# Kernel tuning notes

Measured on AMD Instinct MI355X. Metric: run time of the kernel, lower is better.

## Reference

```python
"""Hybrid autoregressive decoder layer with parallel head groups (Hymba-style integration).

Each layer is two adaLN-modulated, post-normalised (DeepNorm) residual sub-layers:
  1) token mixing: one combined input projection whose columns are partitioned among
     head group A = DeepSeek sparse attention (lightning indexer, causal top-k key selection,
        gathered multi-query attention with T5 relative-position bias), and
     head group B = multi-head latent attention (low-rank q and kv, decoupled rotary key);
     group outputs are concatenated over heads and mapped by one output projection;
  2) channel mixing: gated MLP with a causal depthwise width-3 convolution on the gate
     branch between the up-projection and the SiLU.
  x <- LayerNorm(alpha * x + (1 + gate(c)) * sublayer(x * (1 + scale(c)) + shift(c)))
Inputs: x (B,S,D) f32, c (B,D) f32, positions (B,S) int32, per-layer weights stacked on a
leading DEPTH axis, rel_bias (32, A_HEADS) shared by all layers.
Output: (B,S,D).
"""
import math
import jax
import jax.numpy as jnp
from jax import lax
import numpy as np

D_MODEL = 4096
BATCH = 4
SEQ = 2048
DEPTH = 1

A_HEAD_DIM = 128
A_HEADS = D_MODEL // (2 * A_HEAD_DIM)
IDX_HEADS = 32
IDX_HEAD_DIM = 128
IDX_ROPE_DIM = 64
TOPK_MAX = 256
V_HEAD_DIM = 128
B_HEADS = D_MODEL // (2 * V_HEAD_DIM)
Q_LORA_RANK = 1024
KV_LORA_RANK = 512
QK_NOPE_DIM = 128
QK_ROPE_DIM = 64
D_FF = 11008
CONV_WIDTH = 3
REL_BUCKETS = 32
REL_MAX_DIST = 128
ROPE_THETA = 10000.0
Q_BLOCK = 128
LN_EPS = 1e-5
RMS_EPS = 1e-6
NEG_INF = -1e30
DEEPNORM_ALPHA = (2 * DEPTH) ** 0.25
DEEPNORM_BETA = (8 * DEPTH) ** -0.25
MIX_WIDTH = A_HEADS * A_HEAD_DIM + B_HEADS * V_HEAD_DIM
IN_SPLITS = (A_HEADS * A_HEAD_DIM, A_HEAD_DIM, A_HEAD_DIM,
             IDX_HEADS * IDX_HEAD_DIM, IDX_HEAD_DIM, IDX_HEADS,
             Q_LORA_RANK, KV_LORA_RANK, QK_ROPE_DIM)
IN_WIDTH = sum(IN_SPLITS)
SPLIT_POINTS = [int(v) for v in np.cumsum(IN_SPLITS)[:-1]]


def layer_norm(x, g, b):
    xf = x.astype(jnp.float32)
    mu = jnp.mean(xf, axis=-1, keepdims=True)
    var = jnp.mean(jnp.square(xf - mu), axis=-1, keepdims=True)
    y = (xf - mu) * lax.rsqrt(var + LN_EPS)
    return (y * g.astype(jnp.float32) + b.astype(jnp.float32)).astype(x.dtype)


def rms_norm(x, g):
    xf = x.astype(jnp.float32)
    y = xf * lax.rsqrt(jnp.mean(jnp.square(xf), axis=-1, keepdims=True) + RMS_EPS)
    return (y * g.astype(jnp.float32)).astype(x.dtype)


def rope(x, pos):
    half = x.shape[-1] // 2
    freqs = ROPE_THETA ** (-jnp.arange(half, dtype=jnp.float32) / half)
    ang = pos.astype(jnp.float32)[:, :, None] * freqs
    cos = jnp.cos(ang)[:, :, None, :].astype(x.dtype)
    sin = jnp.sin(ang)[:, :, None, :].astype(x.dtype)
    x1, x2 = x[..., :half], x[..., half:]
    return jnp.concatenate([x1 * cos - x2 * sin, x1 * sin + x2 * cos], axis=-1)


def rel_bucket(rel):
    n = jnp.maximum(rel, 0)
    max_exact = REL_BUCKETS // 2
    nf = jnp.maximum(n, 1).astype(jnp.float32)
    large = max_exact + (jnp.log(nf / max_exact) / math.log(REL_MAX_DIST / max_exact)
                         * (REL_BUCKETS - max_exact)).astype(jnp.int32)
    large = jnp.minimum(large, REL_BUCKETS - 1)
    return jnp.where(n < max_exact, n, large)


def dsa_attention(q, k, v, iq, ik, iw, pos, rel_bias):
    B_, S = q.shape[0], q.shape[1]
    topk = min(TOPK_MAX, S // 4)
    nope = IDX_HEAD_DIM - IDX_ROPE_DIM
    iq = jnp.concatenate([iq[..., :nope], rope(iq[..., nope:], pos)], axis=-1)
    ik_h = ik[:, :, None, :]
    ik = jnp.concatenate([ik_h[..., :nope], rope(ik_h[..., nope:], pos)], axis=-1)[:, :, 0, :]
    iw = iw * (IDX_HEADS ** -0.5)
    idx_scale = IDX_HEAD_DIM ** -0.5
    att_scale = A_HEAD_DIM ** -0.5
    key_idx = jnp.arange(S)
    gather = jax.vmap(lambda arr, ii: arr[ii])

    def block(i):
        t0 = i * Q_BLOCK
        qb = lax.dynamic_slice_in_dim(q, t0, Q_BLOCK, axis=1)
        iqb = lax.dynamic_slice_in_dim(iq, t0, Q_BLOCK, axis=1)
        iwb = lax.dynamic_slice_in_dim(iw, t0, Q_BLOCK, axis=1)
        posb = lax.dynamic_slice_in_dim(pos, t0, Q_BLOCK, axis=1)
        tq = t0 + jnp.arange(Q_BLOCK)
        causal = key_idx[None, :] <= tq[:, None]
        dots = jnp.einsum('bthd,bsd->bths', iqb, ik, preferred_element_type=jnp.float32) * idx_scale
        score = jnp.einsum('bths,bth->bts', jax.nn.relu(dots), iwb.astype(jnp.float32))
        score = jnp.where(causal[None], score, NEG_INF)
        _, sel = lax.top_k(score, topk)
        valid = sel <= tq[None, :, None]
        k_sel = gather(k, sel)
        v_sel = gather(v, sel)
        pos_sel = gather(pos, sel)
        bias = rel_bias[rel_bucket(posb[:, :, None] - pos_sel)]
        logits = jnp.einsum('bthd,btkd->bhtk', qb, k_sel, preferred_element_type=jnp.float32) * att_scale
        logits = logits + jnp.transpose(bias, (0, 3, 1, 2)).astype(jnp.float32)
        logits = jnp.where(valid[:, None], logits, NEG_INF)
        p = jax.nn.softmax(logits, axis=-1).astype(v.dtype)
        return jnp.einsum('bhtk,btkd->bthd', p, v_sel)

    out = lax.map(block, jnp.arange(S // Q_BLOCK))
    return jnp.moveaxis(out, 0, 1).reshape(B_, S, A_HEADS * A_HEAD_DIM)


def mla_attention(q_lat, kv_lat, k_rope, pos, q_norm_g, w_uq, kv_norm_g, w_ukv):
    B_, S = q_lat.shape[0], q_lat.shape[1]
    q = (rms_norm(q_lat, q_norm_g) @ w_uq).reshape(B_, S, B_HEADS, QK_NOPE_DIM + QK_ROPE_DIM)
    q = jnp.concatenate([q[..., :QK_NOPE_DIM], rope(q[..., QK_NOPE_DIM:], pos)], axis=-1)
    kv = (rms_norm(kv_lat, kv_norm_g) @ w_ukv).reshape(B_, S, B_HEADS, QK_NOPE_DIM + V_HEAD_DIM)
    k_r = jnp.broadcast_to(rope(k_rope[:, :, None, :], pos), (B_, S, B_HEADS, QK_ROPE_DIM))
    k = jnp.concatenate([kv[..., :QK_NOPE_DIM], k_r], axis=-1)
    v = kv[..., QK_NOPE_DIM:]
    scale = (QK_NOPE_DIM + QK_ROPE_DIM) ** -0.5
    key_idx = jnp.arange(S)

    def block(i):
        t0 = i * Q_BLOCK
        qb = lax.dynamic_slice_in_dim(q, t0, Q_BLOCK, axis=1)
        tq = t0 + jnp.arange(Q_BLOCK)
        logits = jnp.einsum('bthd,bshd->bhts', qb, k, preferred_element_type=jnp.float32) * scale
        logits = jnp.where((key_idx[None, :] <= tq[:, None])[None, None], logits, NEG_INF)
        p = jax.nn.softmax(logits, axis=-1).astype(v.dtype)
        return jnp.einsum('bhts,bshd->bthd', p, v)

    out = lax.map(block, jnp.arange(S // Q_BLOCK))
    return jnp.moveaxis(out, 0, 1).reshape(B_, S, B_HEADS * V_HEAD_DIM)


def causal_dwconv(h, w, b):
    S = h.shape[1]
    hp = jnp.pad(h, ((0, 0), (CONV_WIDTH - 1, 0), (0, 0)))
    out = b
    for j in range(CONV_WIDTH):
        out = out + w[j] * hp[:, j:j + S]
    return out


def conv_glu_ffn(u, w_gate, w_up, conv_w, conv_b, w_down):
    g = causal_dwconv(u @ w_gate, conv_w, conv_b)
    return (jax.nn.silu(g) * (u @ w_up)) @ w_down


def setup_inputs(seed: int = 0) -> dict:
    key = jax.random.key(seed)
    ks = jax.random.split(key, 24)
    f32 = jnp.float32
    L = DEPTH

    def nrm(k, shape, scale):
        return jax.random.normal(k, shape, f32) * scale

    x = nrm(ks[0], (BATCH, SEQ, D_MODEL), 1.0)
    c = nrm(ks[1], (BATCH, D_MODEL), 1.0)
    positions = (jax.random.randint(ks[2], (BATCH, 1), 0, 1024, dtype=jnp.int32)
                 + jnp.arange(SEQ, dtype=jnp.int32)[None, :])
    w_ada = nrm(ks[3], (L, D_MODEL, 6 * D_MODEL), 0.1 * D_MODEL ** -0.5)
    b_ada = nrm(ks[4], (L, 6 * D_MODEL), 0.01)
    col_scale = np.ones((IN_WIDTH,), np.float32)
    v_off = IN_SPLITS[0] + IN_SPLITS[1]
    col_scale[v_off:v_off + A_HEAD_DIM] = DEEPNORM_BETA
    w_in = nrm(ks[5], (L, D_MODEL, IN_WIDTH), D_MODEL ** -0.5) * jnp.asarray(col_scale)
    rel_bias = nrm(ks[6], (REL_BUCKETS, A_HEADS), 0.5)
    q_norm_g = 1.0 + nrm(ks[7], (L, Q_LORA_RANK), 0.02)
    w_uq = nrm(ks[8], (L, Q_LORA_RANK, B_HEADS * (QK_NOPE_DIM + QK_ROPE_DIM)), Q_LORA_RANK ** -0.5)
    kv_norm_g = 1.0 + nrm(ks[9], (L, KV_LORA_RANK), 0.02)
    w_uk = nrm(ks[10], (L, KV_LORA_RANK, B_HEADS, QK_NOPE_DIM), KV_LORA_RANK ** -0.5)
    w_uv = nrm(ks[11], (L, KV_LORA_RANK, B_HEADS, V_HEAD_DIM), DEEPNORM_BETA * KV_LORA_RANK ** -0.5)
    w_ukv = jnp.concatenate([w_uk, w_uv], axis=-1).reshape(L, KV_LORA_RANK, B_HEADS * (QK_NOPE_DIM + V_HEAD_DIM))
    w_o = nrm(ks[12], (L, MIX_WIDTH, D_MODEL), DEEPNORM_BETA * MIX_WIDTH ** -0.5)
    ln1_g = 1.0 + nrm(ks[13], (L, D_MODEL), 0.02)
    ln1_b = nrm(ks[14], (L, D_MODEL), 0.02)
    w_gate = nrm(ks[15], (L, D_MODEL, D_FF), D_MODEL ** -0.5)
    w_up = nrm(ks[16], (L, D_MODEL, D_FF), DEEPNORM_BETA * D_MODEL ** -0.5)
    conv_w = nrm(ks[17], (L, CONV_WIDTH, D_FF), CONV_WIDTH ** -0.5)
    conv_b = nrm(ks[18], (L, D_FF), 0.02)
    w_down = nrm(ks[19], (L, D_FF, D_MODEL), DEEPNORM_BETA * D_FF ** -0.5)
    ln2_g = 1.0 + nrm(ks[20], (L, D_MODEL), 0.02)
    ln2_b = nrm(ks[21], (L, D_MODEL), 0.02)
    return {'x': x, 'c': c, 'positions': positions, 'w_ada': w_ada, 'b_ada': b_ada,
            'w_in': w_in, 'rel_bias': rel_bias, 'q_norm_g': q_norm_g, 'w_uq': w_uq,
            'kv_norm_g': kv_norm_g, 'w_ukv': w_ukv, 'w_o': w_o, 'ln1_g': ln1_g, 'ln1_b': ln1_b,
            'w_gate': w_gate, 'w_up': w_up, 'conv_w': conv_w, 'conv_b': conv_b,
            'w_down': w_down, 'ln2_g': ln2_g, 'ln2_b': ln2_b}


def reference(x, c, positions, w_ada, b_ada, w_in, rel_bias, q_norm_g, w_uq, kv_norm_g, w_ukv,
              w_o, ln1_g, ln1_b, w_gate, w_up, conv_w, conv_b, w_down, ln2_g, ln2_b):
    B_, S = x.shape[0], x.shape[1]
    c_act = jax.nn.silu(c)
    for l in range(DEPTH):
        mod = (c_act @ w_ada[l] + b_ada[l])[:, None, :]
        sh_a, sc_a, g_a, sh_f, sc_f, g_f = jnp.split(mod, 6, axis=-1)
        u = x * (1 + sc_a) + sh_a
        a_q, a_k, a_v, i_q, i_k, i_w, b_ql, b_kvl, b_kr = jnp.split(u @ w_in[l], SPLIT_POINTS, axis=-1)
        y_a = dsa_attention(a_q.reshape(B_, S, A_HEADS, A_HEAD_DIM), a_k, a_v,
                            i_q.reshape(B_, S, IDX_HEADS, IDX_HEAD_DIM), i_k, i_w,
                            positions, rel_bias)
        y_b = mla_attention(b_ql, b_kvl, b_kr, positions, q_norm_g[l], w_uq[l], kv_norm_g[l], w_ukv[l])
        mix = jnp.concatenate([y_a, y_b], axis=-1) @ w_o[l]
        x = layer_norm(DEEPNORM_ALPHA * x + (1 + g_a) * mix, ln1_g[l], ln1_b[l])
        u = x * (1 + sc_f) + sh_f
        y = conv_glu_ffn(u, w_gate[l], w_up[l], conv_w[l], conv_b[l], w_down[l])
        x = layer_norm(DEEPNORM_ALPHA * x + (1 + g_f) * y, ln2_g[l], ln2_b[l])
    return x
```

## Files before the change

kernel.hip:

```cpp
#include <hip/hip_runtime.h>
#include <cstdio>
#include <cstdint>

namespace pg8 {
#define PG8_LAS __attribute__((address_space(3)))
typedef unsigned short bf16_t;
typedef short bf16x8 __attribute__((ext_vector_type(8)));
typedef float f32x4 __attribute__((ext_vector_type(4)));
typedef unsigned u32x4 __attribute__((ext_vector_type(4)));
constexpr int BM = 256, BK = 64, HALF = 128, HTB = HALF * BK * 2  , STAGE_BYTES = 8 * HTB, NXCD = 8, WGM = 8;

__host__ __device__ __forceinline__ int lds_byte(int r, int c) { const int st = (r >> 4) * 2 + (c >> 5), rr = r & 15, cc = c & 31, ob = rr * 64 + cc * 2; return st * 1024 + (ob ^ (((ob >> 9) & 1) << 5)); }
__host__ __device__ __forceinline__ void stage_rc(int b, int& R, int& C) { const int st = b / 1024, sb = b % 1024, swz = sb ^ (((sb >> 9) & 1) << 5); R = (st >> 1) * 16 + swz / 64; C = (st & 1) * 32 + (swz % 64) / 2; }
__host__ __device__ __forceinline__ int perm32(int rho) { const int n = rho >> 4, i = rho & 15; return 8 * (i >> 2) + 4 * n + (i & 3); }

struct Unit { int pm, pn; };
struct Gemm { const bf16_t* A; const bf16_t* Bt; int lda, K; };
typedef int i32x4 __attribute__((ext_vector_type(4)));
typedef int i32x8 __attribute__((ext_vector_type(8)));
__device__ __forceinline__ i32x8 cat8(bf16x8 lo, bf16x8 hi) { return __builtin_shufflevector(__builtin_bit_cast(i32x4, lo), __builtin_bit_cast(i32x4, hi), 0, 1, 2, 3, 4, 5, 6, 7); }

struct StaticOrder {
    int nM, nN, nwg, G, c;
    __host__ __device__ void init(int M, int N, int G_, int c_) { nM = M / BM; nN = N / BM; nwg = nM * nN; G = G_; c = c_; }
// ... 67 lines not shown
                }
                if (kind == 1 || kind == 2) {
                    ss += __shfl_xor(ss, 16); ss += __shfl_xor(ss, 32);
                    if (fq == 0) { if (kind == 1) RSQQ[(size_t)row * 16 + (pn - 26) * 4 + wc] = ss; else RSQK[(size_t)row * 8 + (pn - 30) * 4 + wc] = ss; }
                }
            }
    }
};

template <bool ISQ> struct EpiUp {
    static constexpr bool PERM = true, AFTER_DRAIN = false;
    bf16_t* O; int ldc; const float* RSQ; const float* ROPE;
    __device__ __forceinline__ void operator()(const f32x4 (&acc)[2][2][4][2], const Unit& u, int wr, int wc, int fr, int fq) const {
        const int row0 = u.pm * BM + wr * 64 + fr, col0 = u.pn * BM + wc * 32 + 8 * fq, i0 = 16 * (wc & 1) + 4 * fq;
#pragma unroll
        for (int ai = 0; ai < 2; ++ai)
#pragma unroll
            for (int m = 0; m < 4; ++m) {
                const int row = row0 + ai * HALF + m * 16; float rs;
                if (ISQ) { const f32x4* p = (const f32x4*)(RSQ + (size_t)row * 16); const f32x4 a = p[0], b = p[1], c = p[2], d = p[3];
                    const float s = ((a[0] + a[1]) + (a[2] + a[3])) + ((b[0] + b[1]) + (b[2] + b[3])) + ((c[0] + c[1]) + (c[2] + c[3])) + ((d[0] + d[1]) + (d[2] + d[3]));
                    rs = (0.07216878364870322f * 1.4426950408889634f / 32.0f) / sqrtf(s * (1.0f / 1024.0f) + 1e-6f); }
                else { const f32x4* p = (const f32x4*)(RSQ + (size_t)row * 8); const f32x4 a = p[0], b = p[1];
                    const float s = ((a[0] + a[1]) + (a[2] + a[3])) + ((b[0] + b[1]) + (b[2] + b[3]));
                    rs = (1.0f / 16.0f) / sqrtf(s * (1.0f / 512.0f) + 1e-6f); }
#pragma unroll
                for (int bj = 0; bj < 2; ++bj) {
                    f32x4 v0 = acc[ai][bj][m][0] * rs, v1 = acc[ai][bj][m][1] * rs;
                    if (ISQ) { if ((4 * u.pn + 2 * bj + (wc >> 1)) % 3 == 2) rope8(v0, v1, ROPE + ((size_t)row * 32 + i0) * 2); }
                    *(u32x4*)(O + (size_t)row * ldc + col0 + bj * HALF) = pack8(v0, v1);
                }
            }
    }
};

struct EpiVT {
    static constexpr bool PERM = true, AFTER_DRAIN = false;
    bf16_t* O; const float* RSQ;
    __device__ __forceinline__ void operator()(const f32x4 (&acc)[2][2][4][2], const Unit& u, int wr, int wc, int fr, int fq) const {
        const int row0 = u.pm * BM + wr * 64 + fr, col0 = u.pn * BM + wc * 32 + 8 * fq;
        f32x4 rs[2][2];
#pragma unroll
        for (int bj = 0; bj < 2; ++bj)
#pragma unroll
            for (int e = 0; e < 8; ++e) { const f32x4* p = (const f32x4*)(RSQ + (size_t)(col0 + bj * HALF + e) * 8); const f32x4 a = p[0], b = p[1];
                const float s = ((a[0] + a[1]) + (a[2] + a[3])) + ((b[0] + b[1]) + (b[2] + b[3]));
                rs[bj][e >> 2][e & 3] = (1.0f / 16.0f) / sqrtf(s * (1.0f / 512.0f) + 1e-6f); }
#pragma unroll
        for (int ai = 0; ai < 2; ++ai)
#pragma unroll
            for (int m = 0; m < 4; ++m) { bf16_t* rowp = O + (size_t)(row0 + ai * HALF + m * 16) * 8192 + col0;
#pragma unroll
                for (int bj = 0; bj < 2; ++bj) *(u32x4*)(rowp + bj * HALF) = pack8(acc[ai][bj][m][0] * rs[bj][0], acc[ai][bj][m][1] * rs[bj][1]); }
    }
};

template <bool LNR, int ASH> struct EpiZ {
    static constexpr bool PERM = false, AFTER_DRAIN = false;
    const float* R; float* Z; const float* gate;
    static constexpr float alpha = 1.189207115002721f, ascale = 1.0f / (float)(1 << ASH);
    const float* RS; const float* LG; const float* LB;
    __device__ __forceinline__ void operator()(const f32x4 (&acc)[2][2][4][2], const Unit& u, int wr, int wc, int fr, int fq) const {
        const int row0 = u.pm * BM + wr * 64 + fr, col0 = u.pn * BM + wc * 32 + 4 * fq;
        const float* gp = gate + (size_t)((u.pm * BM) >> 11) * 24576 + col0;
#pragma unroll
        for (int bj = 0; bj < 2; ++bj)
#pragma unroll
            for (int n = 0; n < 2; ++n) {
                const f32x4 gv = (*(const f32x4*)(gp + bj * HALF + 16 * n) + 1.0f) * ascale; f32x4 lg = gv, lb = gv;
                if (LNR) { lg = *(const f32x4*)(LG + col0 + bj * HALF + 16 * n) * alpha; lb = *(const f32x4*)(LB + col0 + bj * HALF + 16 * n) * alpha; }
#pragma unroll
                for (int ai = 0; ai < 2; ++ai)
#pragma unroll
                    for (int m = 0; m < 4; ++m) { const int row = row0 + ai * HALF + m * 16; const size_t ro = (size_t)row * 4096 + col0 + bj * HALF + 16 * n;
                        const f32x4 r = *(const f32x4*)(R + ro); f32x4 res;
                        if (LNR) { typedef float f32x2 __attribute__((ext_vector_type(2))); const f32x2 ms = *(const f32x2*)(RS + 2 * (size_t)row); res = (r - ms.x) * ms.y * lg + lb; } else res = r * alpha;
                        *(f32x4*)(Z + ro) = res + gv * acc[ai][bj][m][n]; } }
    }
};

template <class Epi, class Sched, bool ALIGN_EPI = false, bool SP2 = false, bool FP8 = false>
__device__ __forceinline__ void gemm_phase(PG8_LAS unsigned char* lds, const Gemm g, const Sched& S, const Epi& E) {
    const int tid = threadIdx.x, wid = __builtin_amdgcn_readfirstlane(tid >> 6), lane = tid & 63, wr = wid >> 2, wc = wid & 3, fr = lane & 15, fq = lane >> 4;
    const int K = g.K, nt = K / BK, lda = g.lda;
    unsigned voffA[2], voffB[2];
#pragma unroll
    for (int i = 0; i < 2; ++i) { int R, C; stage_rc(tid * 16 + i * 8192, R, C); const int Rb = Epi::PERM ? ((R & ~31) + perm32(R & 31)) : R;
        voffA[i] = (unsigned)(R * lda + C) * 2u; voffB[i] = (unsigned)(Rb * K + C) * 2u; }
    const size_t kstep = (size_t)(BK * 2);
    const size_t hstep = (size_t)HALF * K * 2, hstepA = (size_t)HALF * lda * 2;
    const size_t tstep = 2 * hstep, tstepA = 2 * hstepA;
    const unsigned ldsw = (unsigned)wid * 1024u;
    const int aoff = lds_byte(wr * 64 + fr, fq * 8), boff = lds_byte(wc * 32 + fr, fq * 8);
#define PG8_SA(b, h) (((b) * 2 + (h)) * HTB)
#define PG8_SB(b, h) ((4 + (b) * 2 + (h)) * HTB)
#define PG8_STAGE(bufoff, gbase, voff) do { _Pragma("unroll") for (int _i = 0; _i < 2; ++_i) \
        __builtin_amdgcn_global_load_lds((const unsigned*)((const char*)(gbase) + (voff)[_i]), (PG8_LAS unsigned*)(lds + (bufoff) + ldsw + _i * 8192), 16, 0, 0); } while (0)
#define PG8_LDA(dst, b, h) do { if constexpr (FP8) { _Pragma("unroll") for (int m = 0; m < 4; ++m) dst##8[m] = __builtin_shufflevector(*(const PG8_LAS i32x4*)(lds + PG8_SA(b, h) + aoff + m * 2048), *(const PG8_LAS i32x4*)(lds + PG8_SA(b, h) + aoff + m * 2048 + 1024), 0, 1, 2, 3, 4, 5, 6, 7); } \
        else { _Pragma("unroll") for (int m = 0; m < 4; ++m) _Pragma("unroll") for (int k = 0; k < 2; ++k) dst[m][k] = *(const PG8_LAS bf16x8*)(lds + PG8_SA(b, h) + aoff + m * 2048 + k * 1024); } } while (0)
#define PG8_LDB(dst, b, h) do { if constexpr (FP8) { _Pragma("unroll") for (int n = 0; n < 2; ++n) dst##8[n] = __builtin_shufflevector(*(const PG8_LAS i32x4*)(lds + PG8_SB(b, h) + boff + n * 2048), *(const PG8_LAS i32x4*)(lds + PG8_SB(b, h) + boff + n * 2048 + 1024), 0, 1, 2, 3, 4, 5, 6, 7); } \
        else { _Pragma("unroll") for (int n = 0; n < 2; ++n) _Pragma("unroll") for (int k = 0; k < 2; ++k) dst[n][k] = *(const PG8_LAS bf16x8*)(lds + PG8_SB(b, h) + boff + n * 2048 + k * 1024); } } while (0)
#define PG8_MMA(ai, bj, At, Bt) do { __builtin_amdgcn_s_setprio(1); \
        if constexpr (FP8) { _Pragma("unroll") for (int m = 0; m < 4; ++m) _Pragma("unroll") for (int n = 0; n < 2; ++n) \
            asm volatile("v_mfma_f32_16x16x128_f8f6f4 %0, %1, %2, %0" : "+v"(acc[ai][bj][m][n]) : "v"(Bt##8[n]), "v"(At##8[m])); } \
        else { _Pragma("unroll") for (int m = 0; m < 4; ++m) _Pragma("unroll") for (int n = 0; n < 2; ++n) _Pragma("unroll") for (int k = 0; k < 2; ++k) \
            acc[ai][bj][m][n] = __builtin_amdgcn_mfma_f32_16x16x32_bf16(Bt[n][k], At[m][k], acc[ai][bj][m][n], 0, 0, 0); } \
// ... 63 lines not shown
            PG8_LDA(At, 1, 1); PG8_STAGE(PG8_SA(1, 0), a3, voffA);
            PG8_BAR; PG8_WAIT_L(0); PG8_MMA(1, 0, At, B0); PG8_BAR; PG8_SCHED;
            PG8_STAGE(PG8_SB(1, 1), b3 + hstep, voffB);
            PG8_WAIT_V(6); PG8_BAR; PG8_MMA(1, 1, At, B1); PG8_BAR;
            }
        }
        if constexpr (ALIGN_EPI) { if (wr == 0) PG8_BAR; }
        if constexpr (!Epi::AFTER_DRAIN) { E(acc, cur, wr, wc, fr, fq); S.done(cur); }
        if (!has_next) break;
#pragma unroll
        for (int a = 0; a < 2; ++a)
#pragma unroll
            for (int b = 0; b < 2; ++b)
#pragma unroll
                for (int m = 0; m < 4; ++m)
#pragma unroll
                    for (int n = 0; n < 2; ++n) acc[a][b][m][n] = (f32x4){0.f, 0.f, 0.f, 0.f};
        cur = nxt; cA = nA; cB = nB; ++ui;
        if constexpr (ALIGN_EPI) { if (wr == 1) PG8_BAR; }
    }
    PG8_WAIT_V(0);
    if constexpr (!ALIGN_EPI) { if (wr == 0) PG8_BAR; }
    PG8_BAR;
    if constexpr (Epi::AFTER_DRAIN) { E.fused(acc, cur, wr, wc, fr, fq, lds, wid, lane); S.done(cur); }
#undef PG8_SA
#undef PG8_SB
#undef PG8_STAGE
#undef PG8_LDA
#undef PG8_LDB
#undef PG8_MMA
#undef PG8_WAIT_V
#undef PG8_WAIT_L
#undef PG8_BAR
#undef PG8_SCHED
}
}
constexpr int NWAVES = 8;
constexpr int BATCH = 4, SEQ = 2048, D = 4096, M = BATCH * SEQ, FF = 11008, NIN = 8192  , NGU = 2 * FF;
constexpr int N_PHASES = 11;
#ifndef DSA_NAIVE
#define DSA_NAIVE 0
#endif
#ifndef MK_ONE_LAUNCH
#define MK_ONE_LAUNCH 1
#endif
constexpr float LN_EPS = 1e-5f, ALPHA = 1.189207115002721f;

constexpr size_t MiB = 1u << 20;
constexpr size_t WS_CTL = 0, CTL_ZERO_BYTES = 1 * MiB;
constexpr size_t WS_MOD = 1 * MiB, WS_ROPE = 2 * MiB, WS_RSQQ = 4 * MiB, WS_RSQK = 4 * MiB + 512 * 1024, WS_IW = 5 * MiB, WS_VTA = 6 * MiB, WS_RS1 = 4 * MiB + 768 * 1024  ;
constexpr size_t WS_WIN = 8 * MiB  , WS_WINB = 24 * MiB  , WS_WUQ = 72 * MiB, WS_WUKV = 78 * MiB, WS_WO = 82 * MiB, WS_WGU = 114 * MiB, WS_WD = 286 * MiB;
constexpr size_t WS_U = 372 * MiB, WS_AQ = 436 * MiB, WS_AKV = 468 * MiB, WS_IQ = 472 * MiB, WS_IKX = 536 * MiB, WS_QL = 540 * MiB, WS_KVL = 556 * MiB;
constexpr size_t WS_QB = 564 * MiB, WS_KV = 612 * MiB, WS_KN = 612 * MiB, WS_VT = 644 * MiB, WS_SC = 676 * MiB, WS_MIX = 740 * MiB, WS_Z1 = 804 * MiB, WS_X1 = 932 * MiB;
constexpr size_t WS_GU = 436 * MiB  , WS_H = 1060 * MiB, WS_U8 = 1232 * MiB  , WS_END = 1264 * MiB;
static_assert(WS_GU + (size_t)M * NGU * 2 <= WS_X1, "GU overlay");
constexpr int CW_TMO = 0, CW_CODE = 1, CW_BAR = 4096;

constexpr int RING_OFF = 0, RING_BYTES = 131072;
constexpr int LDSCTL_OFF = 135168, MISC_OFF = LDSCTL_OFF + 320;
constexpr int LDS_BYTES = 147456;

#define GAS __attribute__((address_space(1)))
#define LAS __attribute__((address_space(3)))
typedef unsigned short bf16;
typedef unsigned v4u __attribute__((ext_vector_type(4)));
typedef unsigned v2u __attribute__((ext_vector_type(2)));
typedef float f32x4 __attribute__((ext_vector_type(4)));
typedef float f32x2 __attribute__((ext_vector_type(2)));
typedef GAS unsigned gu32;
#define RLX_AGENT __ATOMIC_RELAXED, __HIP_MEMORY_SCOPE_AGENT
#define LDS_WAIT() asm volatile("s_waitcnt lgkmcnt(0)" ::: "memory")
#define VM_WAIT() asm volatile("s_waitcnt vmcnt(0)" ::: "memory")
__device__ __forceinline__ unsigned f2bf(float f) { unsigned u = __builtin_bit_cast(unsigned, f); return (u + 0x7fffu + ((u >> 16) & 1u)) >> 16; }
__device__ __forceinline__ unsigned pk2(float lo, float hi) { return f2bf(lo) | (f2bf(hi) << 16); }
__device__ __forceinline__ float bflo(unsigned w) { return __builtin_bit_cast(float, w << 16); }
__device__ __forceinline__ float bfhi(unsigned w) { return __builtin_bit_cast(float, w & 0xffff0000u); }

#define XB_TMO      128
#define XB_XCNT(j)  (256  + 64 * (j))
#define XB_XSUB(j)  (1280 + 64 * (j))
#define XB_XGEN(j)  (2304 + 64 * (j))
#define XB_TOP      3328
#define XB_TOPGEN   3392
#define XCD_BAR_WORDS 3456
#define XB_SPIN_CAP (1u << 18)
__device__ __forceinline__ unsigned xb_ld(unsigned* p)              { return __hip_atomic_load(p, __ATOMIC_RELAXED, __HIP_MEMORY_SCOPE_AGENT); }
__device__ __forceinline__ unsigned xb_add(unsigned* p, unsigned v) { return __hip_atomic_fetch_add(p, v, __ATOMIC_RELAXED, __HIP_MEMORY_SCOPE_AGENT); }
__device__ __forceinline__ unsigned xb_xcc_id() { return (unsigned)__builtin_amdgcn_s_getreg((3 << 11) | 20) & 0xFu; }
#define XB_SPIN(cond, bar) do { unsigned _sp = 0; while (cond) { __builtin_amdgcn_s_sleep(1); \
    if ((++_sp & 255u) == 0u) { if (xb_ld(&(bar)[XB_TMO])) break; if (_sp > XB_SPIN_CAP) { atomicAdd(&(bar)[XB_TMO], 1u); break; } } } } while (0)
struct XcdBarrier { unsigned* bar; unsigned x; volatile LAS unsigned* st; };
__device__ __forceinline__ XcdBarrier xcd_barrier_post(unsigned* bar, volatile LAS unsigned* st) {
    XcdBarrier b; b.bar = bar; b.x = xb_xcc_id(); b.st = st;
    if (threadIdx.x == 0) (void)xb_add(&bar[XB_XCNT(b.x)], 1u);
    return b;
}
__device__ __forceinline__ void xcd_barrier_complete(unsigned* bar, unsigned x, unsigned& nloc, unsigned& nx) {
    const unsigned G = gridDim.x * gridDim.y * gridDim.z;
    unsigned sum, cnt, mine, sp = 0u;
    for (;;) {
        sum = 0u; cnt = 0u; mine = 0u;
#pragma unroll
        for (unsigned j = 0; j < 16; ++j) { const unsigned c = xb_ld(&bar[XB_XCNT(j)]); sum += c; cnt += (c > 0u) ? 1u : 0u; mine = (j == x) ? c : mine; }
        if (sum == G) break;
        __builtin_amdgcn_s_sleep(1);
        if ((++sp & 255u) == 0u) { if (xb_ld(&bar[XB_TMO])) break; if (sp > XB_SPIN_CAP) { atomicAdd(&bar[XB_TMO], 1u); break; } }
    }
    nloc = mine > 0u ? mine : 1u; nx = cnt > 0u ? cnt : 1u;
// ... 165 lines not shown
                  else { v4u o; o.x = pk2(s[0], s[132]); o.y = pk2(s[2 * 132], s[3 * 132]); o.z = pk2(s[4 * 132], s[5 * 132]); o.w = pk2(s[6 * 132], s[7 * 132]); \
                  if (j.n0 + n < j.N) *(v4u*)((j.kind == 1 ? (bf16*)(F.ws + WS_WINB) : j.WT) + (size_t)R_ * j.K + j.k0 + 8 * c) = o; } } } \
            __syncthreads(); } while (0)
        for (int t = tb; t < te; t += 2) { TR_STEP(ldA, t); if (t + 1 < te) TR_STEP(ldB, t + 1); }
#undef TR_STEP
    }
}

__device__ __forceinline__ void ln_stats(const f32x4 (&v)[16], float& mean, float& rstd) {
    float s = 0.f;
#pragma unroll
    for (int j = 0; j < 16; ++j) s += (v[j][0] + v[j][1]) + (v[j][2] + v[j][3]);
    mean = wave_sum(s) * (1.0f / D); float q = 0.f;
#pragma unroll
    for (int j = 0; j < 16; ++j) { const f32x4 d = v[j] - mean; q += (d[0] * d[0] + d[1] * d[1]) + (d[2] * d[2] + d[3] * d[3]); }
    rstd = 1.0f / sqrtf(wave_sum(q) * (1.0f / D) + LN_EPS);
}
template <int KIND> __device__ __forceinline__ void row_pass(Frame& F) {
    const float* mod = (const float*)(F.ws + WS_MOD); bf16* U = (bf16*)(F.ws + WS_U);
    LAS float* VA = (LAS float*)F.lds; LAS float* VB = VA + 4096;
    const float* src = KIND == 1 ? F.in[I_X] : (KIND == 6 ? (const float*)(F.ws + WS_Z1) : F.out);
    int cur = -1;
    for (int blk = F.vcu; blk < M / 32; blk += F.G) {
        const int bt = blk >> 6;
        if (KIND == 10 ? cur < 0 : bt != cur) {
            __syncthreads();
            const float* mb = mod + (size_t)bt * 24576; const int c = 8 * F.tid;
#pragma unroll
            for (int e = 0; e < 8; e += 4) { f32x4 va, vb;
                if (KIND == 1) { va = *(const f32x4*)(mb + 4096 + c + e) + 1.0f; vb = *(const f32x4*)(mb + c + e); }
                else if (KIND == 6) { const f32x4 s1 = *(const f32x4*)(mb + 4 * 4096 + c + e) + 1.0f; va = *(const f32x4*)(F.in[I_LN1G] + c + e) * s1; vb = *(const f32x4*)(F.in[I_LN1B] + c + e) * s1 + *(const f32x4*)(mb + 3 * 4096 + c + e); }
                else { va = *(const f32x4*)(F.in[I_LN2G] + c + e); vb = *(const f32x4*)(F.in[I_LN2B] + c + e); }
                *(LAS f32x4*)(VA + c + e) = va; *(LAS f32x4*)(VB + c + e) = vb; }
            __syncthreads(); cur = bt;
        }
#pragma unroll 1
        for (int r = 0; r < 4; ++r) { const int m = blk * 32 + 4 * F.wave + r; const char* rp = (const char*)(src + (size_t)m * D); const unsigned lo = (unsigned)F.lane * 16u;
            f32x4 v[16];
#pragma unroll
            for (int j = 0; j < 16; ++j) v[j] = KIND == 1 ? __builtin_nontemporal_load((const f32x4*)(rp + (lo + 1024u * j))) : *(const f32x4*)(rp + (lo + 1024u * j));
            float mean = 0.f, rstd = 1.f;
            if (KIND != 1) { ln_stats(v, mean, rstd); if (KIND == 6 && F.lane == 0) *(f32x2*)((float*)(F.ws + WS_RS1) + 2 * (size_t)m) = (f32x2){mean, rstd}; }
#pragma unroll
            for (int j = 0; j < 16; ++j) { const f32x4 va = *(const LAS f32x4*)(VA + 4 * F.lane + 256 * j), vb = *(const LAS f32x4*)(VB + 4 * F.lane + 256 * j);
                const f32x4 o = KIND == 1 ? v[j] * va + vb : (v[j] - mean) * rstd * va + vb;
                if (KIND == 10) *(f32x4*)((char*)(F.out + (size_t)m * D) + (lo + 1024u * j)) = o;
                else { v2u w; w.x = pk2(o[0], o[1]); w.y = pk2(o[2], o[3]); *(v2u*)((char*)(U + (size_t)m * D) + ((unsigned)F.lane * 8u + 512u * j)) = w;
                    if (KIND == 1) { int w8 = 0; w8 = __builtin_amdgcn_cvt_pk_fp8_f32(o[0], o[1], w8, false); w8 = __builtin_amdgcn_cvt_pk_fp8_f32(o[2], o[3], w8, true);
                        *(unsigned*)((unsigned char*)(F.ws + WS_U8) + (size_t)m * D + ((unsigned)F.lane * 4u + 256u * j)) = (unsigned)w8; } }
                if ((j & 3) == 3) __builtin_amdgcn_sched_barrier(0); } }
    }
    __syncthreads();
}
__device__ __forceinline__ void p8_hpass(Frame& F) {
    const bf16* GU = (const bf16*)(F.ws + WS_GU); bf16* H = (bf16*)(F.ws + WS_H);
    const float* cw = F.in[I_CW]; const float* cb = F.in[I_CB];
    constexpr int NCG = FF / 8, RB = 32, NITEM = NCG * (M / RB);
    for (int it = (int)blockIdx.x * 512 + F.tid; it < NITEM; it += F.G * 512) {
        const int cg = it % NCG, rb = it / NCG, c = cg * 8, m0 = rb * RB, t0 = m0 & (SEQ - 1);
        const size_t gcol = (size_t)(c >> 7) * 256 + (c & 127);
        float w0[8], w1[8], w2[8], bs[8];
#pragma unroll
        for (int e = 0; e < 8; e += 4) { const f32x4 a = *(const f32x4*)(cw + c + e), b = *(const f32x4*)(cw + FF + c + e), d = *(const f32x4*)(cw + 2 * FF + c + e), s = *(const f32x4*)(cb + c + e);
#pragma unroll
            for (int k = 0; k < 4; ++k) { w0[e + k] = a[k]; w1[e + k] = b[k]; w2[e + k] = d[k]; bs[e + k] = s[k]; } }
        v4u g1 = (v4u){0u, 0u, 0u, 0u}, g0 = (v4u){0u, 0u, 0u, 0u};
        const bf16* gp = GU + (size_t)m0 * NGU + gcol; bf16* hp = H + (size_t)m0 * FF + c;
        if (t0 >= 2) { g1 = *(const v4u*)(gp - NGU); g0 = *(const v4u*)(gp - 2 * NGU); }
#pragma unroll 1
        for (int r = 0; r < RB; r += 2) {
            v4u g2[2], up[2];
#pragma unroll
            for (int q = 0; q < 2; ++q) { g2[q] = __builtin_nontemporal_load((const v4u*)(gp + q * NGU)); up[q] = __builtin_nontemporal_load((const v4u*)(gp + q * NGU + 128)); }
#pragma unroll
            for (int q = 0; q < 2; ++q) { float o[8];
#pragma unroll
                for (int e = 0; e < 8; ++e) { const unsigned x2 = g2[q][e >> 1], x1 = g1[e >> 1], x0 = g0[e >> 1], xu = up[q][e >> 1];
                    const float a2 = (e & 1) ? bfhi(x2) : bflo(x2), a1 = (e & 1) ? bfhi(x1) : bflo(x1), a0 = (e & 1) ? bfhi(x0) : bflo(x0), uu = (e & 1) ? bfhi(xu) : bflo(xu);
                    const float gg = bs[e] + w0[e] * a0 + w1[e] * a1 + w2[e] * a2;
                    o[e] = gg / (1.0f + __expf(-gg)) * uu; }
                v4u w; w.x = pk2(o[0], o[1]); w.y = pk2(o[2], o[3]); w.z = pk2(o[4], o[5]); w.w = pk2(o[6], o[7]);
                *(v4u*)(hp + q * FF) = w;
                g0 = g1; g1 = g2[q]; }
            gp += 2 * NGU; hp += 2 * FF;
        }
    }
}


namespace att {
typedef float f32x16 __attribute__((ext_vector_type(16)));
typedef short bf16x8 __attribute__((ext_vector_type(8)));
constexpr int VP = 144;
constexpr int KREG = 32768, BUF_STRIDE = 57344;
constexpr int X_OFF = 2 * BUF_STRIDE;
__device__ __forceinline__ int swap23(int r) { return (r & ~12) | ((r & 4) << 1) | ((r & 8) >> 1); }
__device__ __forceinline__ unsigned sortable(float f) { const unsigned u = __builtin_bit_cast(unsigned, f); return (u & 0x80000000u) ? ~u : (u | 0x80000000u); }

template <int OFF> __device__ __forceinline__ void lds_rd128(bf16x8& d, unsigned addr) { asm volatile("ds_read_b128 %0, %1 offset:%2" : "=v"(d) : "v"(addr), "n"(OFF)); }
template <int N> __device__ __forceinline__ void lgkm_wait(bf16x8& d) { asm volatile("s_waitcnt lgkmcnt(%1)" : "+v"(d) : "n"(N)); }
struct Stg {
    const unsigned char* base;
    unsigned koff[4], kstep[4], voff[3];
    unsigned ldsk, ldsv;
    int nk, nv;
    template <int E> __device__ __forceinline__ void k() { if (E < nk) __builtin_amdgcn_global_load_lds((const unsigned*)(base + koff[E]), (LAS unsigned*)(unsigned long long)(ldsk + E * 1024), 16, 0, 0); }
    template <int E> __device__ __forceinline__ void v() { if (E < nv) __builtin_amdgcn_global_load_lds((const unsigned*)(base + voff[E]), (LAS unsigned*)(unsigned long long)(ldsv + E * 1024), 16, 0, 0); }
};
template <int N, int KSTEPS, int KP, int PF> struct SStep {
    static __device__ __forceinline__ void run(bf16x8 (&fr)[PF], f32x16 (&sa)[2], const bf16x8 (&qf)[KSTEPS], unsigned base, Stg& st, bool more) {
        constexpr int NMM = 2 * KSTEPS, kb = N / KSTEPS, s = N % KSTEPS, GAP = NMM / 4;
        lgkm_wait<((NMM - N < PF) ? NMM - N : PF) - 1>(fr[N % PF]);
        sa[kb] = __builtin_amdgcn_mfma_f32_32x32x16_bf16(fr[N % PF], qf[s], sa[kb], 0, 0, 0);
        if constexpr (N + PF < NMM) lds_rd128<32 * ((N + PF) / KSTEPS) * KP + 32 * ((N + PF) % KSTEPS)>(fr[N % PF], base);
        if constexpr (N % 2 == 1 && N < 8) st.template k<N / 2>();
        if constexpr (N % 2 == 1 && N >= 8 && N < 14) st.template v<(N - 8) / 2>();
        if constexpr (N + 1 < NMM) SStep<N + 1, KSTEPS, KP, PF>::run(fr, sa, qf, base, st, more);
    }
};
template <int N, int PF> struct PVStep {
    static __device__ __forceinline__ void run(bf16x8 (&fr)[PF], f32x16 (&o)[4], const bf16x8 (&pf)[4], unsigned base, Stg& st, bool more) {
        constexpr int d = N / 4, ks = N % 4;
        lgkm_wait<((16 - N < PF) ? 16 - N : PF) - 1>(fr[N % PF]);
        o[d] = __builtin_amdgcn_mfma_f32_32x32x16_bf16(fr[N % PF], pf[ks], o[d], 0, 0, 0);
        if constexpr (N + PF < 16) lds_rd128<32 * ((N + PF) / 4) * VP + 32 * ((N + PF) % 4)>(fr[N % PF], base);
        if constexpr (N + 1 < 16) PVStep<N + 1, PF>::run(fr, o, pf, base, st, more);
    }
};
template <int N, int KSTEPS, int KP, int PF> struct SPre { static __device__ __forceinline__ void run(bf16x8 (&fr)[PF], unsigned base) {
    lds_rd128<32 * (N / KSTEPS) * KP + 32 * (N % KSTEPS)>(fr[N], base); if constexpr (N + 1 < PF) SPre<N + 1, KSTEPS, KP, PF>::run(fr, base); } };
template <int N, int PF> struct PVPre { static __device__ __forceinline__ void run(bf16x8 (&fr)[PF], unsigned base) {
    lds_rd128<32 * (N / 4) * VP + 32 * (N % 4)>(fr[N], base); if constexpr (N + 1 < PF) PVPre<N + 1, PF>::run(fr, base); } };
__device__ __forceinline__ void dsa_topk(Frame& F, int b, int q0, int slot) {
    const int tid = F.tid, lane = F.lane, w = F.wave; LAS unsigned char* lds = F.lds; const size_t brow = (size_t)b * SEQ;
    LAS unsigned* bmp = (LAS unsigned*)(lds + X_OFF) + slot * 1024;
    LAS float* rb2 = (LAS float*)(lds + X_OFF + 8192 + 1024);
    {
        const float* SC = (const float*)(F.ws + WS_SC);
// ... 264 lines not shown
    XcdBarrier bar; bar.bar = (unsigned*)(F.ctl + CW_BAR); bar.x = 0; bar.st = nullptr;
    const int lo = args.ph_lo, hi = args.ph_hi;
    if (hi - lo > 1) bar = xcd_barrier_post((unsigned*)(F.ctl + CW_BAR), F.MISC + 8);
#define IN(k) (lo <= (k) && (k) < hi)
#define SEAM(k) do { if (IN(k) && IN((k) + 1)) xcd_barrier(bar); } while (0)
    unsigned char* ws = args.ws;

    if (IN(0)) { p0_prologue(F); SEAM(0); }
    if (IN(1)) { row_pass<1>(F); SEAM(1); }
    if (IN(2)) {
        { pg8::Gemm g{(const bf16*)(ws + WS_U8), (const bf16*)(ws + WS_WIN), D / 2, D / 2}; pg8::StaticOrder S; S.init(M, 4096, F.G, (int)blockIdx.x);
          pg8::EpiProj<true> E{(bf16*)(ws + WS_AQ), (bf16*)(ws + WS_AKV), (bf16*)(ws + WS_IQ), (bf16*)(ws + WS_IKX), (bf16*)(ws + WS_QL), (bf16*)(ws + WS_KVL),
                       (float*)(ws + WS_IW), (float*)(ws + WS_RSQQ), (float*)(ws + WS_RSQK), (const float*)(ws + WS_ROPE)};
          pg8::gemm_phase<pg8::EpiProj<true>, pg8::StaticOrder, true, true, true>(F.lds + RING_OFF, g, S, E); }
        { pg8::Gemm g{(const bf16*)(ws + WS_U), (const bf16*)(ws + WS_WINB), D, D}; pg8::StaticOrder S; S.init(M, 4096, F.G, (int)blockIdx.x);
          pg8::EpiProj<false> E{(bf16*)(ws + WS_AQ), (bf16*)(ws + WS_AKV), (bf16*)(ws + WS_IQ), (bf16*)(ws + WS_IKX), (bf16*)(ws + WS_QL), (bf16*)(ws + WS_KVL),
                       (float*)(ws + WS_IW), (float*)(ws + WS_RSQQ), (float*)(ws + WS_RSQK), (const float*)(ws + WS_ROPE)};
          pg8::gemm_phase<pg8::EpiProj<false>, pg8::StaticOrder, true, true>(F.lds + RING_OFF, g, S, E); }
        SEAM(2);
    }
    if (IN(3)) {
        { pg8::Gemm g{(const bf16*)(ws + WS_QL), (const bf16*)(ws + WS_WUQ), 512, 512}; pg8::StaticOrder S; S.init(M, 3072, F.G, (int)blockIdx.x);
          pg8::EpiUp<true> E{(bf16*)(ws + WS_QB), 3072, (const float*)(ws + WS_RSQQ), (const float*)(ws + WS_ROPE)};
          pg8::gemm_phase<pg8::EpiUp<true>, pg8::StaticOrder, true, true, true>(F.lds + RING_OFF, g, S, E); }
        { pg8::Gemm g{(const bf16*)(ws + WS_KVL), (const bf16*)(ws + WS_WUKV), 256, 256}; pg8::StaticOrder S; S.init(M, 2048, F.G, (int)blockIdx.x);
          pg8::EpiUp<false> E{(bf16*)(ws + WS_KN), 2048, (const float*)(ws + WS_RSQK), nullptr};
          pg8::gemm_phase<pg8::EpiUp<false>, pg8::StaticOrder, true, true, true>(F.lds + RING_OFF, g, S, E); }
        { pg8::Gemm g{(const bf16*)(ws + WS_WUKV) + (size_t)2048 * 256, (const bf16*)(ws + WS_KVL), 256, 256}; pg8::StaticOrder S; S.init(2048, M, F.G, (int)blockIdx.x);
          pg8::EpiVT E{(bf16*)(ws + WS_VT), (const float*)(ws + WS_RSQK)};
          pg8::gemm_phase<pg8::EpiVT, pg8::StaticOrder, true, true, true>(F.lds + RING_OFF, g, S, E); }
        __syncthreads();
        if (blockIdx.x < 128) av_transpose(F, (int)blockIdx.x);
        for (int P = F.vcu; P < 256; P += F.G)     { const int b = P >> 6, j = P & 63; for (int k = 0; k < 2; ++k) indexer_unit(F, b, 16 * (k ? 127 - j : j)); }
        SEAM(3);
    }
    if (IN(4)) {
        for (int P = F.vcu; P < 256; P += F.G)     { const int b = P >> 6, h = (P >> 2) & 15, j = P & 3; for (int k = 0; k < 2; ++k) att::attn_unit<0>(F, b, h, 256 * (k ? 7 - j : j), 0); }
        __syncthreads();
        for (int P = F.vcu; P < 256; P += F.G)     { const int b = P >> 6, j = P & 63;
            __syncthreads();
            for (int k = 0; k < 2; ++k) att::dsa_topk(F, b, 16 * (k ? 127 - j : j), k);
            for (int k = 0; k < 2; ++k) att::attn_unit<1>(F, b, 0, 16 * (k ? 127 - j : j), k); }
        SEAM(4);
    }
    if (IN(5)) {
        pg8::Gemm g{(const bf16*)(ws + WS_MIX), (const bf16*)(ws + WS_WO), D / 2, D / 2};     pg8::StaticOrder S; S.init(M, D, F.G, (int)blockIdx.x);
        pg8::EpiZ<false, 11> E{F.in[I_X], (float*)(ws + WS_Z1), (const float*)(ws + WS_MOD) + 2 * 4096, nullptr, nullptr, nullptr};
        pg8::gemm_phase<pg8::EpiZ<false, 11>, pg8::StaticOrder, true, true, true>(F.lds + RING_OFF, g, S, E);
        SEAM(5);
    }
    if (IN(6)) { row_pass<6>(F); SEAM(6); }
    if (IN(7)) {
        pg8::Gemm g{(const bf16*)(ws + WS_U), (const bf16*)(ws + WS_WGU), D, D}; pg8::StaticOrder S; S.init(M, NGU, F.G, (int)blockIdx.x);
        pg8::EpiPlain E{(bf16*)(ws + WS_GU), NGU};
        pg8::gemm_phase<pg8::EpiPlain, pg8::StaticOrder, true, true>(F.lds + RING_OFF, g, S, E);
        SEAM(7);
    }
    if (IN(8)) { p8_hpass(F); SEAM(8); }
    if (IN(9)) {
        pg8::Gemm g{(const bf16*)(ws + WS_H), (const bf16*)(ws + WS_WD), FF, FF}; pg8::StaticOrder S; S.init(M, D, F.G, (int)blockIdx.x);
        pg8::EpiZ<true, 0> E{(const float*)(ws + WS_Z1), F.out, (const float*)(ws + WS_MOD) + 5 * 4096, (const float*)(ws + WS_RS1), F.in[I_LN1G], F.in[I_LN1B]};
        pg8::gemm_phase<pg8::EpiZ<true, 0>, pg8::StaticOrder, true, true>(F.lds + RING_OFF, g, S, E);
        SEAM(9);
    }
    if (IN(10)) { row_pass<10>(F); }
#undef IN
#undef SEAM
}

extern "C" void kernel_launch(void* const* d_in, const int* in_sizes, int n_in, void* d_out, int out_size, void* d_ws, size_t ws_size, hipStream_t stream) {
    static int grid = 0;
    if (grid == 0) {
        if (n_in != 21 || in_sizes[0] != M * D || out_size != M * D || ws_size < WS_END) { fprintf(stderr, "kernel_launch: unexpected shapes (n_in %d, in0 %d, out %d, ws %zu); nothing launched\n", n_in, n_in > 0 ? in_sizes[0] : -1, out_size, ws_size); grid = -1; return; }
        int dev = 0, cus = 0, per_cu = 0;
        if (hipGetDevice(&dev) != hipSuccess || hipDeviceGetAttribute(&cus, hipDeviceAttributeMultiprocessorCount, dev) != hipSuccess) { grid = -1; return; }
        if (hipFuncSetAttribute((const void*)skel_fwd, hipFuncAttributeMaxDynamicSharedMemorySize, LDS_BYTES) != hipSuccess) { fprintf(stderr, "kernel_launch: hipFuncSetAttribute failed\n"); grid = -1; return; }
        if (hipOccupancyMaxActiveBlocksPerMultiprocessor(&per_cu, (const void*)skel_fwd, NWAVES * 64, LDS_BYTES) != hipSuccess || per_cu < 1)
            fprintf(stderr, "kernel_launch: note: occupancy query reports %d workgroups per CU\n", per_cu);
        (void)hipGetLastError();
        grid = cus;
    }
    if (grid < 0) return;
    if (hipMemsetAsync((char*)d_ws + WS_CTL, 0, CTL_ZERO_BYTES, stream) != hipSuccess) return;
    Args a{};
    for (int i = 0; i < 21; ++i) a.in[i] = (const float*)d_in[i];
    a.out = (float*)d_out; a.ws = (unsigned char*)d_ws;
#if MK_ONE_LAUNCH
    a.ph_lo = 0; a.ph_hi = N_PHASES;
    hipLaunchKernelGGL(skel_fwd, dim3(grid), dim3(NWAVES * 64), LDS_BYTES, stream, a);
#else
    for (int p = 0; p < N_PHASES; ++p) { a.ph_lo = p; a.ph_hi = p + 1; hipLaunchKernelGGL(skel_fwd, dim3(grid), dim3(NWAVES * 64), LDS_BYTES, stream, a); }
#endif
}
```

Baseline: 3.207 ms.

## Fuse causal gate conv and SiLU-GLU into gate/up GEMM epilogue with halo fixup

The gate/up GEMM epilogue now applies the width-3 causal depthwise convolution, SiLU and the up-branch multiply, and writes H directly instead of storing the full bf16 gate/up tensor and re-reading it in a separate pass. Row shifts inside a tile use DPP lane moves, and cross-wave halo rows go through LDS with a barrier. Rows at tile boundaries are saved in f32 to scratch and finished by a small fixup phase. This removes a large intermediate write and read, in exchange for a heavier epilogue, an extra in-epilogue barrier and more complex boundary handling.

```diff
diff --git a/kernel.hip b/kernel.hip
--- a/kernel.hip
+++ b/kernel.hip
@@ -143,6 +143,46 @@
             for (int m = 0; m < 4; ++m) { bf16_t* rowp = O + (size_t)(row0 + ai * HALF + m * 16) * 8192 + col0;
 #pragma unroll
                 for (int bj = 0; bj < 2; ++bj) *(u32x4*)(rowp + bj * HALF) = pack8(acc[ai][bj][m][0] * rs[bj][0], acc[ai][bj][m][1] * rs[bj][1]); }
+    }
+};
+
+struct EpiGLU {
+    static constexpr bool PERM = true, AFTER_DRAIN = false;
+    bf16_t* H; float* GH; float* UPH; const float* cw; const float* cb; PG8_LAS float* halo;
+    static __device__ __forceinline__ float shr1(float prev, float cur) { return __builtin_bit_cast(float, __builtin_amdgcn_update_dpp(__builtin_amdgcn_update_dpp(0, __builtin_bit_cast(int, prev), 0x121, 0xf, 0xf, false), __builtin_bit_cast(int, cur), 0x111, 0xf, 0xf, false)); }
+    static __device__ __forceinline__ float shr2(float prev, float cur) { return __builtin_bit_cast(float, __builtin_amdgcn_update_dpp(__builtin_amdgcn_update_dpp(0, __builtin_bit_cast(int, prev), 0x122, 0xf, 0xf, false), __builtin_bit_cast(int, cur), 0x112, 0xf, 0xf, false)); }
+    __device__ __forceinline__ void operator()(const f32x4 (&acc)[2][2][4][2], const Unit& u, int wr, int wc, int fr, int fq) const {
+        constexpr int FFN = 11008;
+        const int c0 = u.pn * 128 + wc * 32 + 8 * fq, lc = wc * 32 + 8 * fq;
+        float w0[8], w1[8], w2[8], bs[8];
+#pragma unroll
+        for (int e = 0; e < 8; e += 4) { const f32x4 a = *(const f32x4*)(cw + c0 + e), b = *(const f32x4*)(cw + FFN + c0 + e), d = *(const f32x4*)(cw + 2 * FFN + c0 + e), s = *(const f32x4*)(cb + c0 + e);
+#pragma unroll
+            for (int k = 0; k < 4; ++k) { w0[e + k] = a[k]; w1[e + k] = b[k]; w2[e + k] = d[k]; bs[e + k] = s[k]; } }
+#pragma unroll
+        for (int ai = 0; ai < 2; ++ai) { const int q = 2 * ai + wr;
+            if (fr >= 14) { if (q < 3) { PG8_LAS float* hp = halo + ((q + 1) * 2 + (fr - 14)) * 128 + lc; *(PG8_LAS f32x4*)hp = acc[ai][0][3][0]; *(PG8_LAS f32x4*)(hp + 4) = acc[ai][0][3][1]; }
+                            else { float* gp = GH + ((size_t)u.pm * 4 + 2 + (fr - 14)) * FFN + c0; *(f32x4*)gp = acc[ai][0][3][0]; *(f32x4*)(gp + 4) = acc[ai][0][3][1]; } }
+            if (q == 0 && fr < 2) { float* gp = GH + ((size_t)u.pm * 4 + fr) * FFN + c0; *(f32x4*)gp = acc[0][0][0][0]; *(f32x4*)(gp + 4) = acc[0][0][0][1];
+                                    float* up = UPH + ((size_t)u.pm * 2 + fr) * FFN + c0; *(f32x4*)up = acc[0][1][0][0]; *(f32x4*)(up + 4) = acc[0][1][0][1]; } }
+        asm volatile("s_waitcnt lgkmcnt(0)" ::: "memory"); __builtin_amdgcn_s_barrier(); asm volatile("" ::: "memory");
+#pragma unroll
+        for (int ai = 0; ai < 2; ++ai) { const int q = 2 * ai + wr;
+            f32x4 hp0 = (f32x4){0.f, 0.f, 0.f, 0.f}, hp1 = hp0;
+            if (q > 0 && fr >= 14) { const PG8_LAS float* hp = halo + (q * 2 + (fr - 14)) * 128 + lc; hp0 = *(const PG8_LAS f32x4*)hp; hp1 = *(const PG8_LAS f32x4*)(hp + 4); }
+#pragma unroll
+            for (int m = 0; m < 4; ++m) {
+                f32x4 o0, o1;
+#pragma unroll
+                for (int j = 0; j < 8; ++j) { const float G = j < 4 ? acc[ai][0][m][0][j & 3] : acc[ai][0][m][1][j & 3], UP = j < 4 ? acc[ai][1][m][0][j & 3] : acc[ai][1][m][1][j & 3];
+                    float Gp; if (m == 0) Gp = j < 4 ? hp0[j & 3] : hp1[j & 3]; else Gp = j < 4 ? acc[ai][0][m > 0 ? m - 1 : 0][0][j & 3] : acc[ai][0][m > 0 ? m - 1 : 0][1][j & 3];
+                    const float p1 = shr1(Gp, G), p2 = shr2(Gp, G);
+                    const float g = bs[j] + w0[j] * p2 + w1[j] * p1 + w2[j] * G;
+                    const float hv = g * __builtin_amdgcn_rcpf(1.0f + __builtin_amdgcn_exp2f(-1.4426950408889634f * g)) * UP;
+                    if (j < 4) o0[j & 3] = hv; else o1[j & 3] = hv; }
+                *(u32x4*)(H + (size_t)(u.pm * BM + ai * HALF + wr * 64 + m * 16 + fr) * FFN + c0) = pack8(o0, o1);
+            }
+        }
     }
 };
 
@@ -312,8 +352,7 @@
 constexpr size_t WS_WIN = 8 * MiB  , WS_WINB = 24 * MiB  , WS_WUQ = 72 * MiB, WS_WUKV = 78 * MiB, WS_WO = 82 * MiB, WS_WGU = 114 * MiB, WS_WD = 286 * MiB;
 constexpr size_t WS_U = 372 * MiB, WS_AQ = 436 * MiB, WS_AKV = 468 * MiB, WS_IQ = 472 * MiB, WS_IKX = 536 * MiB, WS_QL = 540 * MiB, WS_KVL = 556 * MiB;
 constexpr size_t WS_QB = 564 * MiB, WS_KV = 612 * MiB, WS_KN = 612 * MiB, WS_VT = 644 * MiB, WS_SC = 676 * MiB, WS_MIX = 740 * MiB, WS_Z1 = 804 * MiB, WS_X1 = 932 * MiB;
-constexpr size_t WS_GU = 436 * MiB  , WS_H = 1060 * MiB, WS_U8 = 1232 * MiB  , WS_END = 1264 * MiB;
-static_assert(WS_GU + (size_t)M * NGU * 2 <= WS_X1, "GU overlay");
+constexpr size_t WS_GU = 436 * MiB  , WS_GH = 436 * MiB  , WS_UPH = 444 * MiB  , WS_H = 1060 * MiB, WS_U8 = 1232 * MiB  , WS_END = 1264 * MiB;
 constexpr int CW_TMO = 0, CW_CODE = 1, CW_BAR = 4096;
 
 constexpr int RING_OFF = 0, RING_BYTES = 131072;
@@ -585,38 +624,18 @@
     }
     __syncthreads();
 }
-__device__ __forceinline__ void p8_hpass(Frame& F) {
-    const bf16* GU = (const bf16*)(F.ws + WS_GU); bf16* H = (bf16*)(F.ws + WS_H);
+__device__ __forceinline__ void p8_fixup(Frame& F) {
+    const float* GH = (const float*)(F.ws + WS_GH); const float* UPH = (const float*)(F.ws + WS_UPH); bf16* H = (bf16*)(F.ws + WS_H);
     const float* cw = F.in[I_CW]; const float* cb = F.in[I_CB];
-    constexpr int NCG = FF / 8, RB = 32, NITEM = NCG * (M / RB);
-    for (int it = (int)blockIdx.x * 512 + F.tid; it < NITEM; it += F.G * 512) {
-        const int cg = it % NCG, rb = it / NCG, c = cg * 8, m0 = rb * RB, t0 = m0 & (SEQ - 1);
-        const size_t gcol = (size_t)(c >> 7) * 256 + (c & 127);
-        float w0[8], w1[8], w2[8], bs[8];
-#pragma unroll
-        for (int e = 0; e < 8; e += 4) { const f32x4 a = *(const f32x4*)(cw + c + e), b = *(const f32x4*)(cw + FF + c + e), d = *(const f32x4*)(cw + 2 * FF + c + e), s = *(const f32x4*)(cb + c + e);
-#pragma unroll
-            for (int k = 0; k < 4; ++k) { w0[e + k] = a[k]; w1[e + k] = b[k]; w2[e + k] = d[k]; bs[e + k] = s[k]; } }
-        v4u g1 = (v4u){0u, 0u, 0u, 0u}, g0 = (v4u){0u, 0u, 0u, 0u};
-        const bf16* gp = GU + (size_t)m0 * NGU + gcol; bf16* hp = H + (size_t)m0 * FF + c;
-        if (t0 >= 2) { g1 = *(const v4u*)(gp - NGU); g0 = *(const v4u*)(gp - 2 * NGU); }
-#pragma unroll 1
-        for (int r = 0; r < RB; r += 2) {
-            v4u g2[2], up[2];
-#pragma unroll
-            for (int q = 0; q < 2; ++q) { g2[q] = __builtin_nontemporal_load((const v4u*)(gp + q * NGU)); up[q] = __builtin_nontemporal_load((const v4u*)(gp + q * NGU + 128)); }
-#pragma unroll
-            for (int q = 0; q < 2; ++q) { float o[8];
-#pragma unroll
-                for (int e = 0; e < 8; ++e) { const unsigned x2 = g2[q][e >> 1], x1 = g1[e >> 1], x0 = g0[e >> 1], xu = up[q][e >> 1];
-                    const float a2 = (e & 1) ? bfhi(x2) : bflo(x2), a1 = (e & 1) ? bfhi(x1) : bflo(x1), a0 = (e & 1) ? bfhi(x0) : bflo(x0), uu = (e & 1) ? bfhi(xu) : bflo(xu);
-                    const float gg = bs[e] + w0[e] * a0 + w1[e] * a1 + w2[e] * a2;
-                    o[e] = gg / (1.0f + __expf(-gg)) * uu; }
-                v4u w; w.x = pk2(o[0], o[1]); w.y = pk2(o[2], o[3]); w.z = pk2(o[4], o[5]); w.w = pk2(o[6], o[7]);
-                *(v4u*)(hp + q * FF) = w;
-                g0 = g1; g1 = g2[q]; }
-            gp += 2 * NGU; hp += 2 * FF;
-        }
+    const int total = 32 * 2 * FF;
+    for (int idx = (int)blockIdx.x * 512 + F.tid; idx < total; idx += F.G * 512) {
+        const int c = idx % FF, r = (idx / FF) & 1, pm = idx / (2 * FF);
+        if ((pm & 7) == 0) continue;
+        const float gm2 = r == 0 ? GH[((size_t)(pm - 1) * 4 + 2) * FF + c] : GH[((size_t)(pm - 1) * 4 + 3) * FF + c];
+        const float gm1 = r == 0 ? GH[((size_t)(pm - 1) * 4 + 3) * FF + c] : GH[((size_t)pm * 4 + 0) * FF + c];
+        const float g0 = GH[((size_t)pm * 4 + r) * FF + c];
+        const float g = cb[c] + cw[c] * gm2 + cw[FF + c] * gm1 + cw[2 * FF + c] * g0;
+        H[(size_t)(pm * 256 + r) * FF + c] = (bf16)f2bf(g / (1.0f + __expf(-g)) * UPH[((size_t)pm * 2 + r) * FF + c]);
     }
 }
 
@@ -987,11 +1006,11 @@
     if (IN(6)) { row_pass<6>(F); SEAM(6); }
     if (IN(7)) {
         pg8::Gemm g{(const bf16*)(ws + WS_U), (const bf16*)(ws + WS_WGU), D, D}; pg8::StaticOrder S; S.init(M, NGU, F.G, (int)blockIdx.x);
-        pg8::EpiPlain E{(bf16*)(ws + WS_GU), NGU};
-        pg8::gemm_phase<pg8::EpiPlain, pg8::StaticOrder, true, true>(F.lds + RING_OFF, g, S, E);
+        pg8::EpiGLU E{(bf16*)(ws + WS_H), (float*)(ws + WS_GH), (float*)(ws + WS_UPH), F.in[I_CW], F.in[I_CB], (PG8_LAS float*)(F.lds + RING_BYTES)};
+        pg8::gemm_phase<pg8::EpiGLU, pg8::StaticOrder, true, true>(F.lds + RING_OFF, g, S, E);
         SEAM(7);
     }
-    if (IN(8)) { p8_hpass(F); SEAM(8); }
+    if (IN(8)) { p8_fixup(F); SEAM(8); }
     if (IN(9)) {
         pg8::Gemm g{(const bf16*)(ws + WS_H), (const bf16*)(ws + WS_WD), FF, FF}; pg8::StaticOrder S; S.init(M, D, F.G, (int)blockIdx.x);
         pg8::EpiZ<true, 0> E{(const float*)(ws + WS_Z1), F.out, (const float*)(ws + WS_MOD) + 5 * 4096, (const float*)(ws + WS_RS1), F.in[I_LN1G], F.in[I_LN1B]};
```

After: 3.081 ms. 3.9% less time.
